# Performance work log

Hardware: AMD Instinct MI355X
Metric: run time of the kernel (lower is better)

The kernel has to match this reference:

```python
"""One inference step of a hybrid diffusion / flow-matching backbone (DEPTH layers).

Layer (shared by context and latent tokens, same weights):
  adaLN modulation  : (shift1, scale1, gate1, shift2, scale2, gate2) = SiLU(cond) @ w_mod + b_mod
                      cond = c (per request) for latent tokens, c_ctx (learned constant) for context tokens
  token-mixing sub-layer (sandwich RMSNorm):
      h = RMSNorm(x) * (1 + scale1) + shift1
      one combined projection h @ w_in -> [qA | kA | vA | qB | kB | vB]
      head group A: 2-D neighbourhood attention (min(8,ROWS) x 16 clamped window, learned 2-D relative bias)
      head group B: grouped-query attention, RMS-normalised q/k, 2-D axial rotary on latent tokens
      latent queries attend in ONE softmax to their latent keys plus all context keys;
      context queries attend only to context keys (no position, no window)
      o = concat(A heads, B heads) @ w_out ; x += gate1 * RMSNorm(o)
  channel sub-layer: gated MLP with centred depthwise width-3 conv between up-projection and SiLU gate
      x += gate2 * RMSNorm(ConvFFN(RMSNorm(x) * (1 + scale2) + shift2))

Inputs:
  x_prompt  (BATCH, SEQ, D_MODEL)          context tokens of new requests
  x_sample  (DEC_BATCH, DEC_SEQ, D_MODEL)  noisy latent tokens (grid of DEC_SEQ//GRID_W rows x GRID_W cols)
  c         (DEC_BATCH, D_MODEL)           conditioning vectors of the denoising requests
  cache_a_k, cache_a_v (DEC_BATCH, DEPTH, N_HEADS_A, PAST_LEN, HEAD_DIM)  cached context keys/values, group A
  cache_b_k, cache_b_v (DEC_BATCH, DEPTH, N_KV_B, PAST_LEN, HEAD_DIM)     cached context keys (q/k-normed)/values, group B
  weights (leading dim DEPTH where per-layer), c_ctx (D_MODEL,)
Outputs (tuple):
  y_prompt  (BATCH, SEQ, D_MODEL)
  y_sample  (DEC_BATCH, DEC_SEQ, D_MODEL)
  state_a_k, state_a_v (BATCH, DEPTH, N_HEADS_A, SEQ, HEAD_DIM)
  state_b_k, state_b_v (BATCH, DEPTH, N_KV_B, SEQ, HEAD_DIM)
"""
import jax, jax.numpy as jnp
from jax import lax

D_MODEL = 2048
BATCH = 32
SEQ = 256
DEPTH = 1
DEC_BATCH = 8
DEC_SEQ = 1024
PAST_LEN = 256

GRID_W = 64
HEAD_DIM = 128
N_HEADS_TOTAL = D_MODEL // HEAD_DIM
N_HEADS_A = N_HEADS_TOTAL // 2
N_HEADS_B = N_HEADS_TOTAL - N_HEADS_A
N_KV_B = max(1, N_HEADS_B // 4)
MIX_WIDTH = N_HEADS_TOTAL * HEAD_DIM
WIN_H = 8
WIN_W = 16
D_FF = 5632
ROPE_THETA = 10000.0
EPS = 1e-6
Q_BLOCK = 128
NEG_INF = -1e30
A_WIDTH = N_HEADS_A * HEAD_DIM
B_Q_WIDTH = N_HEADS_B * HEAD_DIM
B_KV_WIDTH = N_KV_B * HEAD_DIM
IN_COLS = 3 * A_WIDTH + B_Q_WIDTH + 2 * B_KV_WIDTH


def rms_norm(x, g):
    xf = x.astype(jnp.float32)
    y = xf * lax.rsqrt(jnp.mean(xf * xf, axis=-1, keepdims=True) + EPS)
    return (y * g.astype(jnp.float32)).astype(x.dtype)


def modulation(cond, w_mod, b_mod):
    m = jax.nn.silu(cond) @ w_mod + b_mod
    return jnp.split(m, 6, axis=-1)


def split_heads(x, n):
    b, l, _ = x.shape
    return x.reshape(b, l, n, HEAD_DIM).transpose(0, 2, 1, 3)


def merge_heads(x):
    b, n, l, d = x.shape
    return x.transpose(0, 2, 1, 3).reshape(b, l, n * d)


def project(h, w_in):
    qkv = h @ w_in
    qa, ka, va, qb, kb, vb = jnp.split(
        qkv, [A_WIDTH, 2 * A_WIDTH, 3 * A_WIDTH, 3 * A_WIDTH + B_Q_WIDTH,
              3 * A_WIDTH + B_Q_WIDTH + B_KV_WIDTH], axis=-1)
    return (split_heads(qa, N_HEADS_A), split_heads(ka, N_HEADS_A), split_heads(va, N_HEADS_A),
            split_heads(qb, N_HEADS_B), split_heads(kb, N_KV_B), split_heads(vb, N_KV_B))


def rope_2d(x):
    l = x.shape[2]
    t = jnp.arange(l)
    half = HEAD_DIM // 2
    freqs = ROPE_THETA ** (-jnp.arange(0, half, 2, dtype=jnp.float32) / half)
    xf = x.astype(jnp.float32)

    def rot(xh, pos):
        ang = pos.astype(jnp.float32)[:, None] * freqs[None, :]
        cos, sin = jnp.cos(ang), jnp.sin(ang)
        x1, x2 = xh[..., :half // 2], xh[..., half // 2:]
        return jnp.concatenate([x1 * cos - x2 * sin, x2 * cos + x1 * sin], axis=-1)

    out = jnp.concatenate([rot(xf[..., :half], t // GRID_W), rot(xf[..., half:], t % GRID_W)], axis=-1)
    return out.astype(x.dtype)


def attend(q, k, v):
    b, hq, lq, dh = q.shape
    hkv = k.shape[1]
    g = hq // hkv
    nblk = lq // Q_BLOCK
    scale = dh ** -0.5
    qb = q.reshape(b, hkv, g, nblk, Q_BLOCK, dh).transpose(3, 0, 1, 2, 4, 5)

    def block(qi):
        s = jnp.einsum('bkgqd,bkld->bkgql', qi, k).astype(jnp.float32) * scale
        p = jax.nn.softmax(s, axis=-1).astype(v.dtype)
        return jnp.einsum('bkgql,bkld->bkgqd', p, v)

    o = lax.map(block, qb)
    return o.transpose(1, 2, 3, 0, 4, 5).reshape(b, hq, lq, dh)


def neighbourhood_attention(q, k, v, k_ctx, v_ctx, rpb):
    b, h, l, dh = q.shape
    rows = l // GRID_W
    kh = min(WIN_H, rows)
    scale = dh ** -0.5
    r = jnp.arange(rows)
    rs = jnp.clip(r - kh // 2, 0, rows - kh)
    row_idx = rs[:, None] + jnp.arange(kh)[None, :]
    col = jnp.arange(GRID_W)
    cs = jnp.clip(col - WIN_W // 2, 0, GRID_W - WIN_W)
    col_valid = (col[None, :] >= cs[:, None]) & (col[None, :] < cs[:, None] + WIN_W)
    qg = q.reshape(b, h, rows, GRID_W, dh)
    kg = k.reshape(b, h, rows, GRID_W, dh)
    vg = v.reshape(b, h, rows, GRID_W, dh)
    k_rows = kg[:, :, row_idx]
    v_rows = vg[:, :, row_idx]
    roff = row_idx - r[:, None] + WIN_H - 1
    coff = jnp.clip(col[None, :] - col[:, None] + WIN_W - 1, 0, 2 * WIN_W - 2)
    bias = rpb[:, roff[:, None, :, None], coff[None, :, None, :]]
    s_nb = jnp.einsum('bhrqd,bhrikd->bhrqik', qg, k_rows).astype(jnp.float32) * scale
    s_nb = s_nb + bias.astype(jnp.float32)
    s_nb = jnp.where(col_valid[:, None, :], s_nb, NEG_INF)
    s_nb = s_nb.reshape(b, h, rows, GRID_W, kh * GRID_W)
    s_ctx = jnp.einsum('bhrqd,bhcd->bhrqc', qg, k_ctx).astype(jnp.float32) * scale
    p = jax.nn.softmax(jnp.concatenate([s_nb, s_ctx], axis=-1), axis=-1).astype(v.dtype)
    p_nb = p[..., :kh * GRID_W].reshape(b, h, rows, GRID_W, kh, GRID_W)
    p_ctx = p[..., kh * GRID_W:]
    o = (jnp.einsum('bhrqik,bhrikd->bhrqd', p_nb, v_rows)
         + jnp.einsum('bhrqc,bhcd->bhrqd', p_ctx, v_ctx))
    return o.reshape(b, h, l, dh)


def conv_ffn(h, w_up, conv_w, conv_b, w_down):
    u = h @ w_up
    up = jnp.pad(u, ((0, 0), (1, 1), (0, 0)))
    u = up[:, :-2] * conv_w[0] + up[:, 1:-1] * conv_w[1] + up[:, 2:] * conv_w[2] + conv_b
    val, gate = jnp.split(u, 2, axis=-1)
    return (jax.nn.silu(gate) * val) @ w_down


def setup_inputs(seed: int = 0) -> dict:
    key = jax.random.key(seed)
    ks = jax.random.split(key, 24)
    f32 = jnp.float32
    nrm = lambda k, s, sc: jax.random.normal(k, s, f32) * sc
    return {
        "x_prompt": nrm(ks[0], (BATCH, SEQ, D_MODEL), 1.0),
        "x_sample": nrm(ks[1], (DEC_BATCH, DEC_SEQ, D_MODEL), 1.0),
        "c": nrm(ks[2], (DEC_BATCH, D_MODEL), 1.0),
        "cache_a_k": nrm(ks[3], (DEC_BATCH, DEPTH, N_HEADS_A, PAST_LEN, HEAD_DIM), 1.0),
        "cache_a_v": nrm(ks[4], (DEC_BATCH, DEPTH, N_HEADS_A, PAST_LEN, HEAD_DIM), 1.0),
        "cache_b_k": nrm(ks[5], (DEC_BATCH, DEPTH, N_KV_B, PAST_LEN, HEAD_DIM), 1.0),
        "cache_b_v": nrm(ks[6], (DEC_BATCH, DEPTH, N_KV_B, PAST_LEN, HEAD_DIM), 1.0),
        "c_ctx": nrm(ks[7], (D_MODEL,), 1.0),
        "w_mod": nrm(ks[8], (DEPTH, D_MODEL, 6 * D_MODEL), D_MODEL ** -0.5),
        "b_mod": nrm(ks[9], (DEPTH, 6 * D_MODEL), 0.01),
        "g_attn_pre": 1.0 + nrm(ks[10], (DEPTH, D_MODEL), 0.01),
        "g_attn_post": 1.0 + nrm(ks[11], (DEPTH, D_MODEL), 0.01),
        "g_ffn_pre": 1.0 + nrm(ks[12], (DEPTH, D_MODEL), 0.01),
        "g_ffn_post": 1.0 + nrm(ks[13], (DEPTH, D_MODEL), 0.01),
        "w_in": nrm(ks[14], (DEPTH, D_MODEL, IN_COLS), D_MODEL ** -0.5),
        "rpb": nrm(ks[15], (DEPTH, N_HEADS_A, 2 * WIN_H - 1, 2 * WIN_W - 1), 0.1),
        "g_qnorm": 1.0 + nrm(ks[16], (DEPTH, HEAD_DIM), 0.01),
        "g_knorm": 1.0 + nrm(ks[17], (DEPTH, HEAD_DIM), 0.01),
        "w_out": nrm(ks[18], (DEPTH, MIX_WIDTH, D_MODEL), MIX_WIDTH ** -0.5),
        "w_up": nrm(ks[19], (DEPTH, D_MODEL, 2 * D_FF), D_MODEL ** -0.5),
        "conv_w": nrm(ks[20], (DEPTH, 3, 2 * D_FF), 3 ** -0.5),
        "conv_b": nrm(ks[21], (DEPTH, 2 * D_FF), 0.01),
        "w_down": nrm(ks[22], (DEPTH, D_FF, D_MODEL), D_FF ** -0.5),
    }


def reference(x_prompt, x_sample, c, cache_a_k, cache_a_v, cache_b_k, cache_b_v, c_ctx,
              w_mod, b_mod, g_attn_pre, g_attn_post, g_ffn_pre, g_ffn_post, w_in, rpb,
              g_qnorm, g_knorm, w_out, w_up, conv_w, conv_b, w_down):
    xp = x_prompt
    xs = x_sample
    st_ak, st_av, st_bk, st_bv = [], [], [], []
    for l in range(DEPTH):
        sh1, sc1, ga1, sh2, sc2, ga2 = modulation(c_ctx[None, :], w_mod[l], b_mod[l])
        h = rms_norm(xp, g_attn_pre[l]) * (1 + sc1) + sh1
        qa, ka, va, qb, kb, vb = project(h, w_in[l])
        qb = rms_norm(qb, g_qnorm[l])
        kb = rms_norm(kb, g_knorm[l])
        oa = attend(qa, ka, va)
        ob = attend(qb, kb, vb)
        o = jnp.concatenate([merge_heads(oa), merge_heads(ob)], axis=-1) @ w_out[l]
        xp = xp + ga1 * rms_norm(o, g_attn_post[l])
        h = rms_norm(xp, g_ffn_pre[l]) * (1 + sc2) + sh2
        f = conv_ffn(h, w_up[l], conv_w[l], conv_b[l], w_down[l])
        xp = xp + ga2 * rms_norm(f, g_ffn_post[l])
        st_ak.append(ka)
        st_av.append(va)
        st_bk.append(kb)
        st_bv.append(vb)

        sh1, sc1, ga1, sh2, sc2, ga2 = modulation(c[:, None, :], w_mod[l], b_mod[l])
        h = rms_norm(xs, g_attn_pre[l]) * (1 + sc1) + sh1
        qa, ka, va, qb, kb, vb = project(h, w_in[l])
        oa = neighbourhood_attention(qa, ka, va, cache_a_k[:, l], cache_a_v[:, l], rpb[l])
        qb = rope_2d(rms_norm(qb, g_qnorm[l]))
        kb = rope_2d(rms_norm(kb, g_knorm[l]))
        kb_all = jnp.concatenate([cache_b_k[:, l], kb], axis=2)
        vb_all = jnp.concatenate([cache_b_v[:, l], vb], axis=2)
        ob = attend(qb, kb_all, vb_all)
        o = jnp.concatenate([merge_heads(oa), merge_heads(ob)], axis=-1) @ w_out[l]
        xs = xs + ga1 * rms_norm(o, g_attn_post[l])
        h = rms_norm(xs, g_ffn_pre[l]) * (1 + sc2) + sh2
        f = conv_ffn(h, w_up[l], conv_w[l], conv_b[l], w_down[l])
        xs = xs + ga2 * rms_norm(f, g_ffn_post[l])

    state_a_k = jnp.stack(st_ak, axis=1)
    state_a_v = jnp.stack(st_av, axis=1)
    state_b_k = jnp.stack(st_bk, axis=1)
    state_b_v = jnp.stack(st_bv, axis=1)
    return (xp, xs, state_a_k, state_a_v, state_b_k, state_b_v)
```

## Files before the change

kernel.hip:

```cpp
#include <hip/hip_runtime.h>
#include <hip/hip_cooperative_groups.h>
#include <cstdio>
#include <cstdint>
namespace cg = cooperative_groups;

#define LAS __attribute__((address_space(3)))
typedef unsigned short bf16_t;
typedef short bf16x8 __attribute__((ext_vector_type(8)));
typedef short s16x4 __attribute__((ext_vector_type(4)));
typedef float f32x4 __attribute__((ext_vector_type(4)));
typedef float f32x16 __attribute__((ext_vector_type(16)));
typedef unsigned u32x4 __attribute__((ext_vector_type(4)));
typedef unsigned u32x2 __attribute__((ext_vector_type(2)));

constexpr int DM = 2048, MTOK = 16384, NCTX = 8192, DFF = 5632, NUP = 11264, NIN = 4608, NMOD = 12288;
constexpr float EPS = 1e-6f;
constexpr int CHROWS = 4096;

constexpr size_t MiB = 1u << 20;
constexpr size_t WS_MOD = 0, WS_WDN = 1 * MiB, WS_XN = 23 * MiB, WS_WIN = 87 * MiB, WS_WOUT = 105 * MiB, WS_WUP = 113 * MiB;
constexpr size_t WS_CAK = 157 * MiB, WS_CAV = 161 * MiB, WS_CBK = 165 * MiB, WS_CBV = 166 * MiB;
constexpr size_t WS_QA = 167 * MiB, WS_KA = 199 * MiB, WS_VA = 231 * MiB, WS_QB = 263 * MiB, WS_KB = 295 * MiB, WS_VB = 303 * MiB;
constexpr size_t WS_O = 311 * MiB, WS_MODP = 311 * MiB;
constexpr size_t WS_P1 = 167 * MiB;
constexpr size_t WS_ACT = 157 * MiB, WS_U = 333 * MiB, WS_X1 = 341 * MiB;
constexpr size_t WS_P2 = 23 * MiB;
constexpr size_t WS_END = 421 * MiB;

constexpr int LDS_BYTES = 147456, MISC_OFF = 147200;
constexpr size_t WS_CTL = 512 * 1024, CTL_BYTES = 16384;

__device__ __forceinline__ unsigned cvt_pk_bf16(float lo, float hi) { unsigned r; asm volatile("v_cvt_pk_bf16_f32 %0, %1, %2" : "=v"(r) : "v"(lo), "v"(hi)); return r; }
__device__ __forceinline__ float bf_lo(unsigned w) { return __uint_as_float(w << 16); }
__device__ __forceinline__ float bf_hi(unsigned w) { return __uint_as_float(w & 0xffff0000u); }
__device__ __forceinline__ int tid_of(int wave_s) { unsigned z = 0u; asm volatile("" : "+v"(z));
    return wave_s * 64 + (int)__builtin_amdgcn_mbcnt_hi(~0u, __builtin_amdgcn_mbcnt_lo(~0u, z)); }
__device__ __forceinline__ float wave_sum(float v) {
#pragma unroll
    for (int o = 1; o < 64; o <<= 1) v += __shfl_xor(v, o);
    return v;
}


#define XB_TMO      128
#define XB_XCNT(j)  (256  + 64 * (j))
#define XB_XSUB(j)  (1280 + 64 * (j))
#define XB_XGEN(j)  (2304 + 64 * (j))
#define XB_TOP      3328
#define XB_TOPGEN   3392
#define XCD_BAR_WORDS 3456
#define XB_SPIN_CAP (1u << 18)
__device__ __forceinline__ unsigned xb_ld(unsigned* p)              { return __hip_atomic_load(p, __ATOMIC_RELAXED, __HIP_MEMORY_SCOPE_AGENT); }
__device__ __forceinline__ unsigned xb_add(unsigned* p, unsigned v) { return __hip_atomic_fetch_add(p, v, __ATOMIC_RELAXED, __HIP_MEMORY_SCOPE_AGENT); }
__device__ __forceinline__ unsigned xb_xcc_id() { return (unsigned)__builtin_amdgcn_s_getreg((3 << 11) | 20) & 0xFu; }
#define XB_SPIN(cond, bar) do { unsigned _sp = 0; while (cond) { __builtin_amdgcn_s_sleep(1); \
    if ((++_sp & 255u) == 0u) { if (xb_ld(&(bar)[XB_TMO])) break; if (_sp > XB_SPIN_CAP) { atomicAdd(&(bar)[XB_TMO], 1u); break; } } } } while (0)
struct XcdBarrier { unsigned* bar; unsigned x; volatile LAS unsigned* st; };
__device__ __forceinline__ XcdBarrier xcd_barrier_post(unsigned* bar, volatile LAS unsigned* st, int wave_s) {
    XcdBarrier b; b.bar = bar; b.x = xb_xcc_id(); b.st = st;
    if (tid_of(wave_s) == 0) (void)xb_add(&bar[XB_XCNT(b.x)], 1u);
    return b;
}
__device__ __forceinline__ void xcd_barrier_complete(unsigned* bar, unsigned x, unsigned& nloc, unsigned& nx) {
    const unsigned G = gridDim.x * gridDim.y * gridDim.z;
    unsigned sum, cnt, mine, sp = 0u;
    for (;;) {
        sum = 0u; cnt = 0u; mine = 0u;
#pragma unroll
        for (unsigned j = 0; j < 16; ++j) { const unsigned c = xb_ld(&bar[XB_XCNT(j)]); sum += c; cnt += (c > 0u) ? 1u : 0u; mine = (j == x) ? c : mine; }
        if (sum == G) break;
        __builtin_amdgcn_s_sleep(1);
        if ((++sp & 255u) == 0u) { if (xb_ld(&bar[XB_TMO])) break; if (sp > XB_SPIN_CAP) { atomicAdd(&bar[XB_TMO], 1u); break; } }
    }
    nloc = mine > 0u ? mine : 1u; nx = cnt > 0u ? cnt : 1u;
}
__device__ __forceinline__ void xcd_barrier(const XcdBarrier& b, int wave_s) {
    asm volatile("s_waitcnt vmcnt(0)" ::: "memory");
    __syncthreads();
    if (tid_of(wave_s) == 0) {
        unsigned* bar = b.bar;
        __builtin_amdgcn_s_waitcnt(0);
        unsigned nloc = b.st[0], nx = b.st[1];
        if (nloc == 0u) { xcd_barrier_complete(bar, b.x, nloc, nx); b.st[0] = nloc; b.st[1] = nx; }
        const unsigned old = xb_add(&bar[XB_XSUB(b.x)], 1u);
        const unsigned gen = old / nloc;
        if (old + 1u == (gen + 1u) * nloc) {
            __builtin_amdgcn_fence(__ATOMIC_RELEASE, "agent");
            asm volatile("s_waitcnt vmcnt(0)" ::: "memory");
// ... 40 lines not shown
    r.x = (unsigned)__builtin_amdgcn_ds_bpermute(src4, (int)w.x); r.y = (unsigned)__builtin_amdgcn_ds_bpermute(src4, (int)w.y);
    r.z = (unsigned)__builtin_amdgcn_ds_bpermute(src4, (int)w.z); r.w = (unsigned)__builtin_amdgcn_ds_bpermute(src4, (int)w.w);
    return r;
}
struct EpiF32 {
    static constexpr bool PERM = false, AFTER_DRAIN = false;
    float* C; int ldc;
    __device__ __forceinline__ void operator()(const f32x4 (&acc)[2][2][4][2], const Unit& u, int wr, int wc, int fr, int fq) const {
        const int row0 = u.pm * BM + wr * 64 + fr, col0 = u.pn * BM + wc * 32 + 4 * fq;
#pragma unroll
        for (int ai = 0; ai < 2; ++ai)
#pragma unroll
            for (int m = 0; m < 4; ++m) { float* rowp = C + (size_t)(row0 + ai * HALF + m * 16) * ldc + col0;
#pragma unroll
                for (int bj = 0; bj < 2; ++bj)
#pragma unroll
                    for (int n = 0; n < 2; ++n) *(f32x4*)(rowp + bj * HALF + n * 16) = acc[ai][bj][m][n]; }
    }
};
struct EpiBf16 {
    static constexpr bool PERM = true, AFTER_DRAIN = false;
    bf16_t* O; int ldc;
    __device__ __forceinline__ void operator()(const f32x4 (&acc)[2][2][4][2], const Unit& u, int wr, int wc, int fr, int fq) const {
        const int ln = fr + 16 * fq, r4 = ln >> 2, c4 = ln & 3, src4 = 4 * (16 * c4 + r4);
        const int row0 = u.pm * BM + wr * 64 + r4, col0 = u.pn * BM + wc * 32 + 8 * c4;
#pragma unroll
        for (int ai = 0; ai < 2; ++ai)
#pragma unroll
            for (int m = 0; m < 4; ++m) { bf16_t* rowp = O + (size_t)(row0 + ai * HALF + m * 16) * ldc + col0;
#pragma unroll
                for (int bj = 0; bj < 2; ++bj) { const f32x4 v0 = acc[ai][bj][m][0], v1 = acc[ai][bj][m][1];
                    u32x4 w; w.x = cvt_pk_bf16(v0[0], v0[1]); w.y = cvt_pk_bf16(v0[2], v0[3]); w.z = cvt_pk_bf16(v1[0], v1[1]); w.w = cvt_pk_bf16(v1[2], v1[3]);
                    *(u32x4*)(rowp + bj * HALF) = quad_xpose(w, src4); } }
    }
};
struct EpiQKV {
    static constexpr bool PERM = true, AFTER_DRAIN = false;
    bf16_t *QA, *KA, *VA, *QB, *KB, *VB; float *sak, *sav, *sbv;
    __device__ __forceinline__ void operator()(const f32x4 (&acc)[2][2][4][2], const Unit& u, int wr, int wc, int fr, int fq) const {
        const int pn = u.pn, pm = u.pm;
        bf16_t* buf; int H, h0; float* st = nullptr;
        if (pn < 4) { buf = QA; H = 8; h0 = 2 * pn; }
        else if (pn < 8) { buf = KA; H = 8; h0 = 2 * (pn - 4); st = sak; }
        else if (pn < 12) { buf = VA; H = 8; h0 = 2 * (pn - 8); st = sav; }
        else if (pn < 16) { buf = QB; H = 8; h0 = 2 * (pn - 12); }
        else if (pn == 16) { buf = KB; H = 2; h0 = 0; }
        else { buf = VB; H = 2; h0 = 0; st = sbv; }
        const bool ctx = pm < 32;
        int b, t0, L; size_t reg;
        if (ctx) { b = pm; t0 = 0; L = 256; reg = 0; } else { b = (pm - 32) >> 2; t0 = ((pm - 32) & 3) * 256; L = 1024; reg = (size_t)NCTX * H * 128; }
#pragma unroll
        for (int bj = 0; bj < 2; ++bj) {
            const int h = h0 + bj;
            const int ln = fr + 16 * fq, r4 = ln >> 2, c4 = ln & 3, src4 = 4 * (16 * c4 + r4);
            bf16_t* base = buf + reg + ((size_t)(b * H + h) * L + t0) * 128 + wc * 32 + 8 * c4;
            float* sbase = st + ((size_t)(b * H + h) * 256) * 128 + wc * 32 + 8 * fq;
#pragma unroll
            for (int ai = 0; ai < 2; ++ai)
#pragma unroll
                for (int m = 0; m < 4; ++m) {
                    const int t = ai * HALF + wr * 64 + m * 16 + fr;
                    const f32x4 v0 = acc[ai][bj][m][0], v1 = acc[ai][bj][m][1];
                    u32x4 w; w.x = cvt_pk_bf16(v0[0], v0[1]); w.y = cvt_pk_bf16(v0[2], v0[3]); w.z = cvt_pk_bf16(v1[0], v1[1]); w.w = cvt_pk_bf16(v1[2], v1[3]);
                    *(u32x4*)(base + (size_t)(t - fr + r4) * 128) = quad_xpose(w, src4);
                    if (ctx && st) { *(f32x4*)(sbase + (size_t)t * 128) = v0; *(f32x4*)(sbase + (size_t)t * 128 + 4) = v1; }
                    asm volatile("" ::: "memory");
                }
        }
    }
};


template <int CTRL> __device__ __forceinline__ float dppf(float old, float src) {
    return __builtin_bit_cast(float, __builtin_amdgcn_update_dpp(__builtin_bit_cast(int, old), __builtin_bit_cast(int, src), CTRL, 0xF, 0xF, false));
}
struct EpiConv {
    static constexpr bool PERM = true, AFTER_DRAIN = false;
    bf16_t* ACT; float* HB; const float* cw; const float* cb; LAS float* H;
    __device__ __forceinline__ void operator()(const f32x4 (&acc)[2][2][4][2], const Unit& u, int wr, int wc, int fr, int fq) const {
        const int pm = u.pm, pn = u.pn;
        const int cl = 32 * wc + 8 * fq, j0 = 128 * pn + cl;
#pragma unroll
        for (int ai = 0; ai < 2; ++ai) { const int blk = ai * 2 + wr;
            if (fr == 0) {
#pragma unroll
                for (int bj = 0; bj < 2; ++bj)
#pragma unroll
                    for (int n = 0; n < 2; ++n) *(LAS f32x4*)(H + ((blk * 2 + 0) * 2 + bj) * 128 + cl + 4 * n) = acc[ai][bj][0][n]; }
            if (fr == 15) {
#pragma unroll
                for (int bj = 0; bj < 2; ++bj)
#pragma unroll
                    for (int n = 0; n < 2; ++n) *(LAS f32x4*)(H + ((blk * 2 + 1) * 2 + bj) * 128 + cl + 4 * n) = acc[ai][bj][3][n]; } }
        if (pm >= 32) { const int lt = pm - 32;
            if (wr == 0 && fr < 2) {
#pragma unroll
                for (int bj = 0; bj < 2; ++bj)
#pragma unroll
                    for (int n = 0; n < 2; ++n) *(f32x4*)(HB + ((size_t)((lt * 4 + fr) * 2 + bj)) * DFF + j0 + 4 * n) = acc[0][bj][0][n]; }
            if (wr == 1 && fr >= 14) {
#pragma unroll
                for (int bj = 0; bj < 2; ++bj)
#pragma unroll
                    for (int n = 0; n < 2; ++n) *(f32x4*)(HB + ((size_t)((lt * 4 + fr - 12) * 2 + bj)) * DFF + j0 + 4 * n) = acc[1][bj][3][n]; } }
        asm volatile("s_waitcnt lgkmcnt(0)" ::: "memory"); __builtin_amdgcn_s_barrier(); asm volatile("" ::: "memory");
        u32x2 keep[2][4];
        const int ln = fr + 16 * fq, r4 = ln >> 2, c4 = ln & 3, src4 = 4 * (16 * c4 + r4);
#pragma unroll
        for (int n = 0; n < 2; ++n) {
            f32x4 w[3][2], bs[2];
#pragma unroll
            for (int bj = 0; bj < 2; ++bj) { bs[bj] = *(const f32x4*)(cb + bj * DFF + j0 + 4 * n);
#pragma unroll
                for (int k = 0; k < 3; ++k) w[k][bj] = *(const f32x4*)(cw + (size_t)k * NUP + bj * DFF + j0 + 4 * n); }
#pragma unroll
            for (int ai = 0; ai < 2; ++ai) { const int blk = ai * 2 + wr;
                f32x4 hu[2], hd[2];
// ... 151 lines not shown
#pragma unroll
  for (int r = 0; r < 16; ++r) p1[r] = fmaf(p1[r], C, mnC);
#pragma unroll
  for (int r = 0; r < 16; ++r) p0[r] = __builtin_amdgcn_exp2f(p0[r]);
}
__device__ __forceinline__ void finishSM(f32x16& p0, f32x16& p1, float alpha, float& l_reg, bf16x8& pa0, bf16x8& pa1, bf16x8& pa2, bf16x8& pa3) {
#pragma unroll
  for (int r = 0; r < 16; ++r) p1[r] = __builtin_amdgcn_exp2f(p1[r]);
  float ps = 0;
#pragma unroll
  for (int r = 0; r < 16; ++r) ps += p0[r];
#pragma unroll
  for (int r = 0; r < 16; ++r) ps += p1[r];
  { auto rr = __builtin_amdgcn_permlane32_swap(__float_as_uint(ps), __float_as_uint(ps), false, false);
    ps = __uint_as_float(rr[0]) + __uint_as_float(rr[1]); }
  l_reg = l_reg * alpha + ps;
#define PK4(P, BASE, OUT) do { unsigned a0 = cvtpk(P[BASE + 0], P[BASE + 1]), a1 = cvtpk(P[BASE + 2], P[BASE + 3]);   \
    unsigned b0 = cvtpk(P[BASE + 4], P[BASE + 5]), b1 = cvtpk(P[BASE + 6], P[BASE + 7]);                              \
    auto r0 = __builtin_amdgcn_permlane32_swap(a0, b0, false, false); auto r1 = __builtin_amdgcn_permlane32_swap(a1, b1, false, false); \
    u32x4 w = {r0[0], r1[0], r0[1], r1[1]}; OUT = *reinterpret_cast<bf16x8*>(&w); } while (0)
  PK4(p0, 0, pa0); PK4(p0, 8, pa1); PK4(p1, 0, pa2); PK4(p1, 8, pa3);
#undef PK4
}
__device__ __forceinline__ void qkt(f32x16& p0, f32x16& p1, const char* Ks, const bf16x8* qr, int r32, int hi) {
  p0 = f32x16{}; p1 = f32x16{};
#pragma unroll
  for (int d0 = 0; d0 < 8; ++d0) { int cb = (d0 * 16 + hi * 8) * 2;
    bf16x8 b0 = *reinterpret_cast<const bf16x8*>(Ks + KSWZ(r32, cb));
    bf16x8 b1 = *reinterpret_cast<const bf16x8*>(Ks + KSWZ(32 + r32, cb));
    p0 = __builtin_amdgcn_mfma_f32_32x32x16_bf16(b0, qr[d0], p0, 0, 0, 0);
    p1 = __builtin_amdgcn_mfma_f32_32x32x16_bf16(b1, qr[d0], p1, 0, 0, 0); }
}
__device__ __forceinline__ int v_st(int k, int c) { const int kk = (k & ~0xC) | ((k & 4) << 1) | ((k & 8) >> 1); return ((kk >> 3) * 4 + (c >> 5)) * 512 + ((kk & 7) * 32 + (c & 31)) * 2; }
__device__ __forceinline__ int v_rd_base(int lane) { return ((lane & 3) << 3) | (((lane >> 2) & 3) << 6) | (((lane >> 4) & 1) << 5) | (((lane >> 5) & 1) << 8); }
constexpr int v_rd_off(int d0, int ks, int half) { return d0 * 512 + ks * 4096 + half * 2048; }
template <int OFF> __device__ __forceinline__ s16x4 tr_read(int vb) {
  s16x4 r; asm volatile("ds_read_b64_tr_b16 %0, %1 offset:%2" : "=&v"(r) : "v"(vb), "i"(OFF) : "memory"); return r;
}
template <int D0> __device__ __forceinline__ void pv_one(f32x16& od, int vb, bf16x8 pa0, bf16x8 pa1, bf16x8 pa2, bf16x8 pa3) {
  const s16x4 l0 = tr_read<v_rd_off(D0, 0, 0)>(vb), h0 = tr_read<v_rd_off(D0, 0, 1)>(vb), l1 = tr_read<v_rd_off(D0, 1, 0)>(vb), h1 = tr_read<v_rd_off(D0, 1, 1)>(vb);
  const s16x4 l2 = tr_read<v_rd_off(D0, 2, 0)>(vb), h2 = tr_read<v_rd_off(D0, 2, 1)>(vb), l3 = tr_read<v_rd_off(D0, 3, 0)>(vb), h3 = tr_read<v_rd_off(D0, 3, 1)>(vb);
  asm volatile("s_waitcnt lgkmcnt(0)" ::: "memory"); SBAR();
#define PK(L, H) (bf16x8){L[0], L[1], L[2], L[3], H[0], H[1], H[2], H[3]}
  od = __builtin_amdgcn_mfma_f32_32x32x16_bf16(pa0, PK(l0, h0), od, 0, 0, 0);
  od = __builtin_amdgcn_mfma_f32_32x32x16_bf16(pa1, PK(l1, h1), od, 0, 0, 0);
  od = __builtin_amdgcn_mfma_f32_32x32x16_bf16(pa2, PK(l2, h2), od, 0, 0, 0);
  od = __builtin_amdgcn_mfma_f32_32x32x16_bf16(pa3, PK(l3, h3), od, 0, 0, 0);
#undef PK
}
__device__ __forceinline__ void pv_d0(f32x16* o, int vb, bf16x8 pa0, bf16x8 pa1, bf16x8 pa2, bf16x8 pa3) {
  pv_one<0>(o[0], vb, pa0, pa1, pa2, pa3); pv_one<1>(o[1], vb, pa0, pa1, pa2, pa3); pv_one<2>(o[2], vb, pa0, pa1, pa2, pa3); pv_one<3>(o[3], vb, pa0, pa1, pa2, pa3);
}

template <bool NB>
__device__ __forceinline__ void attn_body(const bf16_t* __restrict__ Qb, const bf16_t* __restrict__ K0, const bf16_t* __restrict__ V0, int nt0,
                                          const bf16_t* __restrict__ K1, const bf16_t* __restrict__ V1, int NT,
                                          bf16_t* __restrict__ Ob, char* lds, int nb_r0, int nb_krlo, int wave_s) {
  const int tid = tid_of(wave_s);
  const int wid = wave_s, lane = tid & 63, r32 = lane & 31, hi = lane >> 5;
  char* V_lds = lds; char* K_lds = lds + 2 * SHM_V;
  float* ws = (float*)(lds + 2 * SHM_V + 2 * SHM_K) + wid * 64; float* li_l = ws; float* al_l = ws + 32;
  float m_reg = -1e30f, l_reg = 0; f32x16 o[4] = {}; bf16x8 qr[8];
  const bf16_t* Qw = Qb + (size_t)(wid * QBLK + r32) * D + hi * 8;
#pragma unroll
  for (int d0 = 0; d0 < 8; ++d0) qr[d0] = ld8(Qw + d0 * 16);
  const int sr = tid >> 4, sc = (tid & 15) * 8, vst0 = v_st(sr, sc), vst1 = v_st(32 + sr, sc);
  const int vb0 = (int)(uintptr_t)V_lds + v_rd_base(lane);
  const int nq_r = nb_r0 + (wid >> 1), nq_c = 32 * (wid & 1) + r32;
  const int nrs = min(max(nq_r - 4, 0), 8), ncs = min(max(nq_c - 8, 0), 48);
  const float* btab = (const float*)(lds + BIAS_OFF) + 64 + 15 - nq_c + 4 * hi;
  struct { bf16x8 vs0, vs1, ks0, ks1; } sr_[2];
#define KPTR(j) ((j) < nt0 ? K0 + (size_t)(j) * (KVBLK * D) : K1 + (size_t)((j) - nt0) * (KVBLK * D))
#define VPTR(j) ((j) < nt0 ? V0 + (size_t)(j) * (KVBLK * D) : V1 + (size_t)((j) - nt0) * (KVBLK * D))
#define SLOAD(i, j) do { const bf16_t* kp_ = KPTR(j); const bf16_t* vp_ = VPTR(j); \
    sr_[i].vs0 = ld8(vp_ + sr * D + sc); sr_[i].vs1 = ld8(vp_ + (32 + sr) * D + sc); \
    sr_[i].ks0 = ld8(kp_ + sr * D + sc); sr_[i].ks1 = ld8(kp_ + (32 + sr) * D + sc); } while (0)
#define SWRITE(b, i) do { *(bf16x8*)(V_lds + (b) * SHM_V + vst0) = sr_[i].vs0;          \
    *(bf16x8*)(V_lds + (b) * SHM_V + vst1) = sr_[i].vs1; int kc = sc * 2;               \
    *(bf16x8*)(K_lds + (b) * SHM_K + KSWZ(sr, kc)) = sr_[i].ks0;                       \
    *(bf16x8*)(K_lds + (b) * SHM_K + KSWZ(32 + sr, kc)) = sr_[i].ks1; } while (0)
#define SWAIT() asm volatile("s_waitcnt vmcnt(4)" ::: "memory")
#define RESC(a) do { if (__any((a) < 1.f)) { if (hi == 0) al_l[r32] = (a); asm volatile("s_waitcnt lgkmcnt(0)" ::: "memory"); \
    _Pragma("unroll") for (int d = 0; d < 4; ++d) _Pragma("unroll") for (int r = 0; r < 16; ++r) o[d][r] *= al_l[crow(r, hi)]; } } while (0)
#define NBMASK(P0, P1, j) do { if (NB && (j) >= 4) { const int kr_ = nb_krlo + (j) - 4; \
    if ((unsigned)(kr_ - nrs) >= 8u) { _Pragma("unroll") for (int r = 0; r < 16; ++r) { P0[r] = -1e30f; P1[r] = -1e30f; } } \
    else { const float* tb_ = btab + (kr_ - nq_r + 7) * 31; const int kb_ = 4 * hi - ncs; \
      _Pragma("unroll") for (int r = 0; r < 16; ++r) { const int c0_ = (r & 3) + 8 * (r >> 2); \
        P0[r] = ((unsigned)(kb_ + c0_) < 16u) ? P0[r] + tb_[c0_] : -1e30f; \
        P1[r] = ((unsigned)(kb_ + c0_ + 32) < 16u) ? P1[r] + tb_[c0_ + 32] : -1e30f; } } } } while (0)
  f32x16 pA0, pA1, pB0, pB1; float mnA, mnB, alA, alB; bf16x8 pa0, pa1, pa2, pa3;
  constexpr int SE = 0, SO = 1;
  SLOAD(SE, 0); asm volatile("s_waitcnt vmcnt(0)" ::: "memory"); SWRITE(0, SE); __syncthreads();
  qkt(pA0, pA1, K_lds, qr, r32, hi); partialSM(pA0, pA1, m_reg, mnA, alA);
  SLOAD(SO, 1); if (2 < NT) SLOAD(SE, 2);
  SWAIT(); SWRITE(1, SO); __syncthreads();
  for (int j = 1; j + 1 < NT; j += 2) {
    SBAR(); qkt(pB0, pB1, K_lds + SHM_K, qr, r32, hi);
    finishSM(pA0, pA1, alA, l_reg, pa0, pa1, pa2, pa3); SBAR();
    SLOAD(SO, j + 2); SBAR();
    pv_d0(o, vb0, pa0, pa1, pa2, pa3); NBMASK(pB0, pB1, j); partialSM(pB0, pB1, m_reg, mnB, alB);
    __syncthreads(); SWAIT(); SWRITE(0, SE);
    RESC(alB); __syncthreads();
    SBAR(); qkt(pA0, pA1, K_lds, qr, r32, hi);
    finishSM(pB0, pB1, alB, l_reg, pa0, pa1, pa2, pa3); SBAR();
    if (j + 3 < NT) SLOAD(SE, j + 3); SBAR();
    pv_d0(o, vb0 + SHM_V, pa0, pa1, pa2, pa3); NBMASK(pA0, pA1, j + 1); partialSM(pA0, pA1, m_reg, mnA, alA);
    __syncthreads(); SWAIT(); SWRITE(1, SO);
    RESC(alA); __syncthreads();
  }
  SBAR(); qkt(pB0, pB1, K_lds + SHM_K, qr, r32, hi);
  finishSM(pA0, pA1, alA, l_reg, pa0, pa1, pa2, pa3); SBAR();
  pv_d0(o, vb0, pa0, pa1, pa2, pa3); NBMASK(pB0, pB1, NT - 1); partialSM(pB0, pB1, m_reg, mnB, alB);
  __syncthreads(); RESC(alB);
  finishSM(pB0, pB1, alB, l_reg, pa0, pa1, pa2, pa3); SBAR();
  pv_d0(o, vb0 + SHM_V, pa0, pa1, pa2, pa3);
  if (hi == 0) li_l[r32] = l_reg; asm volatile("s_waitcnt lgkmcnt(0)" ::: "memory");
  float rli[16];
#pragma unroll
// ... 158 lines not shown
            __syncthreads();
            if (ch + G < 256) {
                for (int idx = tid; idx < 9 * 2048; idx += 512) { const int j = idx >> 11, k = idx & 2047; const float c = (j == 0) ? c_ctx[k] : cvec[(j - 1) * 2048 + k];
                    cs[k * 9 + j] = c / (1.f + __expf(-c)); }
                __syncthreads();
            }
        }
        LAS float* scr = (LAS float*)(ldsl + wave * 8448);
        constexpr int I_IN = 32 * 144, I_OUT = 32 * 64;
        for (int it = gwi; it < I_IN + I_OUT; it += NGW) {
            if (it < I_IN) transpose_item<false>(w_in, DM, NIN, WIN, scr, it, lane);
            else transpose_item<false>(w_out, DM, DM, WOUT, scr, it - I_IN, lane);
        }
        {
            constexpr int NA8 = 8 * 8 * 256 * 128 / 8, NB8 = 8 * 2 * 256 * 128 / 8;
            for (int i = bx * 512 + tid; i < 2 * NA8 + 2 * NB8; i += G * 512) {
                const float* src; bf16_t* dst; int j = i;
                if (j < NA8) { src = cache_a_k; dst = CAK; } else if ((j -= NA8) < NA8) { src = cache_a_v; dst = CAV; }
                else if ((j -= NA8) < NB8) { src = cache_b_k; dst = CBK; } else { j -= NB8; src = cache_b_v; dst = CBV; }
                const f32x4 a = *(const f32x4*)(src + (size_t)j * 8), b = *(const f32x4*)(src + (size_t)j * 8 + 4);
                u32x4 w; w.x = cvt_pk_bf16(a[0], a[1]); w.y = cvt_pk_bf16(a[2], a[3]); w.z = cvt_pk_bf16(b[0], b[1]); w.w = cvt_pk_bf16(b[2], b[3]);
                *(u32x4*)(dst + (size_t)j * 8) = w;
            }
        }
    }
    SEAM(0);
    if (IN(2)) {
        PHASE_IDS
        for (int m = 2 * gw; m < MTOK; m += 2 * NGW) {
            const float* xr = (m < NCTX) ? x_prompt + (size_t)m * DM : x_sample + (size_t)(m - NCTX) * DM;
            const float* md = MOD + (size_t)((m < NCTX) ? 0 : 1 + ((m - NCTX) >> 10)) * NMOD;
            f32x4 v[2][8]; float ss[2] = {0.f, 0.f};
#pragma unroll
            for (int r2 = 0; r2 < 2; ++r2)
#pragma unroll
                for (int i = 0; i < 8; ++i) v[r2][i] = *(const f32x4*)(xr + (size_t)r2 * DM + 4 * lane + 256 * i);
#pragma unroll
            for (int r2 = 0; r2 < 2; ++r2)
#pragma unroll
                for (int i = 0; i < 8; ++i) ss[r2] += (v[r2][i][0] * v[r2][i][0] + v[r2][i][1] * v[r2][i][1]) + (v[r2][i][2] * v[r2][i][2] + v[r2][i][3] * v[r2][i][3]);
            const float rstd0 = rsqrtf(wave_sum(ss[0]) * (1.f / DM) + EPS), rstd1 = rsqrtf(wave_sum(ss[1]) * (1.f / DM) + EPS);
            bf16_t* orow = XN + (size_t)m * DM;
#pragma unroll
            for (int i = 0; i < 8; ++i) { const int c = 4 * lane + 256 * i;
                const f32x4 g = *(const f32x4*)(g_attn_pre + c), sh = *(const f32x4*)(md + c), sc = *(const f32x4*)(md + 2048 + c);
                const f32x4 gs = g * (sc + 1.f);
                const f32x4 r0 = v[0][i] * rstd0 * gs + sh, r1 = v[1][i] * rstd1 * gs + sh;
                u32x2 w0, w1; w0.x = cvt_pk_bf16(r0[0], r0[1]); w0.y = cvt_pk_bf16(r0[2], r0[3]); w1.x = cvt_pk_bf16(r1[0], r1[1]); w1.y = cvt_pk_bf16(r1[2], r1[3]);
                *(u32x2*)(orow + c) = w0; *(u32x2*)(orow + DM + c) = w1; }
        }
    }
    SEAM(2);
    if (IN(3)) {
        PHASE_IDS
        pg8::Gemm g{XN, WIN, MTOK, NIN, DM}; pg8::StaticOrder S; S.init(MTOK, NIN, G, bx);
        pg8::EpiQKV E{QA, KA, VA, QB, KB, VB, st_ak, st_av, st_bv};
        const int hb = G >> 1;
        if (bx >= hb) {
            LAS float* scr = (LAS float*)(ldsl + wave * 8448);
            constexpr int I_UP = 32 * 352, I_DN = 88 * 64;
            for (int it = wave * (G - hb) + (bx - hb); it < I_UP + I_DN; it += 8 * (G - hb)) {
                if (it < I_UP) transpose_item<true>(w_up, DM, NUP, WUP, scr, it, lane);
                else transpose_item<false>(w_down, DFF, DM, WDN, scr, it - I_UP, lane);
            }
            __syncthreads();
        }
        pg8::gemm_phase<pg8::EpiQKV, pg8::StaticOrder, true>(ldsl, g, S, E, wave_s);
    }
    SEAM(3);
    if (IN(4)) {
        PHASE_IDS
        const int vs = lane >> 3, part = lane & 7, hsel = part >> 2;
        const int ib = 16 * (part & 1);
        const float sgn = (part & 2) ? 1.f : -1.f;
        constexpr int NIQ = MTOK * 8 / 8, NIK = MTOK * 2 / 8;
        for (int itv = gw; itv < NIQ + NIK; itv += NGW) {
            const bool isq = itv < NIQ; const int H = isq ? 8 : 2;
            const int vv = (isq ? itv : itv - NIQ) * 8 + vs;
            bf16_t* p = (isq ? QB : KB) + (size_t)vv * 128 + 16 * part;
            const float* gp = (isq ? g_qnorm : g_knorm) + 16 * part;
            const u32x4 w0 = *(const u32x4*)p, w1 = *(const u32x4*)(p + 8);
            float e[16];
#pragma unroll
            for (int q = 0; q < 4; ++q) { e[2 * q] = bf_lo(w0[q]); e[2 * q + 1] = bf_hi(w0[q]); e[8 + 2 * q] = bf_lo(w1[q]); e[8 + 2 * q + 1] = bf_hi(w1[q]); }
            float ss = 0.f;
#pragma unroll
            for (int j = 0; j < 16; ++j) ss += e[j] * e[j];
            ss += __shfl_xor(ss, 1); ss += __shfl_xor(ss, 2); ss += __shfl_xor(ss, 4);
            const float rstd = rsqrtf(ss * (1.f / 128.f) + EPS);
#pragma unroll
            for (int q = 0; q < 4; ++q) { const f32x4 g = *(const f32x4*)(gp + 4 * q);
#pragma unroll
                for (int t = 0; t < 4; ++t) e[4 * q + t] *= rstd * g[t]; }
            const int nctxv = NCTX * H;
            if (vv >= nctxv) {
                const int t = (vv - nctxv) & 1023; const float pos = (float)(hsel ? (t & 63) : (t >> 6));
#pragma unroll
                for (int j = 0; j < 16; ++j) {
                    const float other = __shfl_xor(e[j], 2);
                    float rev = pos * (exp2f(-(float)(ib + j) * (13.287712379549449f / 32.f)) * 0.15915494309189535f); rev -= floorf(rev);
                    const float sn = __builtin_amdgcn_sinf(rev), cn = __builtin_amdgcn_cosf(rev);
                    e[j] = e[j] * cn + sgn * other * sn;
                }
            } else if (!isq) {
                float* sp = st_bk + (size_t)vv * 128 + 16 * part;
#pragma unroll
                for (int q = 0; q < 4; ++q) *(f32x4*)(sp + 4 * q) = (f32x4){e[4 * q], e[4 * q + 1], e[4 * q + 2], e[4 * q + 3]};
            }
            u32x4 o0, o1;
#pragma unroll
            for (int q = 0; q < 4; ++q) { o0[q] = cvt_pk_bf16(e[2 * q], e[2 * q + 1]); o1[q] = cvt_pk_bf16(e[8 + 2 * q], e[8 + 2 * q + 1]); }
            *(u32x4*)p = o0; *(u32x4*)(p + 8) = o1;
        }
    }
    SEAM(4);
    if (IN(5)) {
        PHASE_IDS
        char* al = (char*)lds;
#ifndef AT_MASK
#define AT_MASK 15
#endif
        if (AT_MASK & 1) for (int u0 = bx; u0 < 256; u0 += G) { const int u = (G == 256) ? ((u0 & 7) * 32 + (u0 >> 3)) : u0;
                const int b = u >> 3, h = u & 7; const size_t off = ((size_t)(b * 8 + h) * 256) * 128;
                att::attn_body<false>(QA + off, KA + off, VA + off, 4, KA + off, VA + off, 4, OB + (size_t)(b * 256) * DM + h * 128, al, 0, 0, wave_s);
                __syncthreads();
        }
        if (AT_MASK & 2) for (int u0 = bx; u0 < 256; u0 += G) { const int u = (G == 256) ? ((u0 & 7) * 32 + (u0 >> 3)) : u0;
                const int b = u >> 3, qh = u & 7, kvh = qh >> 2; const size_t qoff = ((size_t)(b * 8 + qh) * 256) * 128, koff = ((size_t)(b * 2 + kvh) * 256) * 128;
                att::attn_body<false>(QB + qoff, KB + koff, VB + koff, 4, KB + koff, VB + koff, 4, OB + (size_t)(b * 256) * DM + 1024 + qh * 128, al, 0, 0, wave_s);
                __syncthreads();
        }
        if (AT_MASK & 4) for (int u0 = bx; u0 < 256; u0 += G) { const int u = (G == 256) ? ((u0 & 7) * 32 + (u0 >> 3)) : u0;
                const int b = u >> 5, qh = (u >> 2) & 7, qb = u & 3, kvh = qh >> 2;
                const size_t qoff = (size_t)NCTX * 8 * 128 + ((size_t)(b * 8 + qh) * 1024 + qb * 256) * 128;
                const size_t coff = ((size_t)(b * 2 + kvh) * 256) * 128, koff = (size_t)NCTX * 2 * 128 + ((size_t)(b * 2 + kvh) * 1024) * 128;
                att::attn_body<false>(QB + qoff, CBK + coff, CBV + coff, 4, KB + koff, VB + koff, 20, OB + (size_t)(NCTX + b * 1024 + qb * 256) * DM + 1024 + qh * 128, al, 0, 0, wave_s);
                __syncthreads();
        }
        if (AT_MASK & 8) for (int u0 = bx; u0 < 256; u0 += G) { const int u = (G == 256) ? ((u0 & 7) * 32 + (u0 >> 3)) : u0;
                const int b = u >> 5, h = (u >> 2) & 7, qb = u & 3;
                float* bt = (float*)(al + att::BIAS_OFF);
                for (int i = tid; i < att::BIAS_FLOATS; i += 512) { const int k = i - 64; bt[i] = (k >= 0 && k < 465) ? rpb[h * 465 + k] * (1.f / att::SCALE) : 0.f; }
                const int krlo = (qb == 0 || qb == 1) ? 0 : (qb == 2 ? 4 : 8), nrows = (qb == 0 || qb == 3) ? 8 : 12;
                const size_t qoff = (size_t)NCTX * 8 * 128 + ((size_t)(b * 8 + h) * 1024 + qb * 256) * 128;
                const size_t coff = ((size_t)(b * 8 + h) * 256) * 128, koff = (size_t)NCTX * 8 * 128 + ((size_t)(b * 8 + h) * 1024 + krlo * 64) * 128;
                att::attn_body<true>(QA + qoff, CAK + coff, CAV + coff, 4, KA + koff, VA + koff, 4 + nrows, OB + (size_t)(NCTX + b * 1024 + qb * 256) * DM + h * 128, al, qb * 4, krlo, wave_s);
                __syncthreads();
        }
    }
    SEAM(5);
    if (IN(6)) {
        pg8::Gemm g{OB, WOUT, MTOK, DM, DM}; pg8::StaticOrder S; S.init(MTOK, DM, G, bx);
        pg8::EpiBf16 E{P1, DM};
        pg8::gemm_phase<pg8::EpiBf16, pg8::StaticOrder, true>(ldsl, g, S, E, wave_s);
    }
    SEAM(6);
    if (IN(7)) {
        PHASE_IDS
        for (int m = 2 * gw; m < MTOK; m += 2 * NGW) {
            const float* xr = (m < NCTX) ? x_prompt + (size_t)m * DM : x_sample + (size_t)(m - NCTX) * DM;
            const float* md = MOD + (size_t)((m < NCTX) ? 0 : 1 + ((m - NCTX) >> 10)) * NMOD;
            const bf16_t* pr = P1 + (size_t)m * DM;
            float v[2][4][8]; float ss[2] = {0.f, 0.f};
            u32x4 pw[2][4];
#pragma unroll
            for (int r2 = 0; r2 < 2; ++r2)
#pragma unroll
                for (int i = 0; i < 4; ++i) pw[r2][i] = *(const u32x4*)(pr + (size_t)r2 * DM + 8 * lane + 512 * i);
#pragma unroll
            for (int r2 = 0; r2 < 2; ++r2)
#pragma unroll
                for (int i = 0; i < 4; ++i)
#pragma unroll
                    for (int q = 0; q < 4; ++q) { const float lo_ = bf_lo(pw[r2][i][q]), hi_ = bf_hi(pw[r2][i][q]); v[r2][i][2 * q] = lo_; v[r2][i][2 * q + 1] = hi_; ss[r2] += lo_ * lo_ + hi_ * hi_; }
            float rstd[2]; rstd[0] = rsqrtf(wave_sum(ss[0]) * (1.f / DM) + EPS); rstd[1] = rsqrtf(wave_sum(ss[1]) * (1.f / DM) + EPS);
            float ss2[2] = {0.f, 0.f};
#pragma unroll
            for (int i = 0; i < 4; ++i) { const int c = 8 * lane + 512 * i;
                float gg[8];
#pragma unroll
                for (int h2 = 0; h2 < 2; ++h2) {
                    const f32x4 g = *(const f32x4*)(g_attn_post + c + 4 * h2), ga = *(const f32x4*)(md + 4096 + c + 4 * h2);
#pragma unroll
                    for (int e = 0; e < 4; ++e) gg[4 * h2 + e] = g[e] * ga[e]; }
#pragma unroll
                for (int r2 = 0; r2 < 2; ++r2) {
                    const f32x4 xa = *(const f32x4*)(xr + (size_t)r2 * DM + c), xb = *(const f32x4*)(xr + (size_t)r2 * DM + c + 4);
                    float r[8];
#pragma unroll
                    for (int e = 0; e < 8; ++e) { r[e] = (e < 4 ? xa[e & 3] : xb[e & 3]) + gg[e] * (v[r2][i][e] * rstd[r2]); v[r2][i][e] = r[e]; ss2[r2] += r[e] * r[e]; }
                    u32x4 w; w.x = cvt_pk_bf16(r[0], r[1]); w.y = cvt_pk_bf16(r[2], r[3]); w.z = cvt_pk_bf16(r[4], r[5]); w.w = cvt_pk_bf16(r[6], r[7]);
                    *(u32x4*)(X1B + (size_t)(m + r2) * DM + c) = w; } }
            float rs2[2]; rs2[0] = rsqrtf(wave_sum(ss2[0]) * (1.f / DM) + EPS); rs2[1] = rsqrtf(wave_sum(ss2[1]) * (1.f / DM) + EPS);
// ... 169 lines not shown
```

Before: 1.721 ms.

## Fuse group-B query RMSNorm and 2-D rotary into attention Q load

The separate pass that normalised and rotated the group-B queries now processes only keys. The query RMSNorm and axial rotary are applied in registers inside the attention kernel when Q is loaded, which removes a read-modify-write pass over the large QB buffer. The QKV epilogue now writes the accumulator quad directly instead of applying a transposed quad permutation, and tid_of plus PHASE_IDS placement are adjusted. The store layout change has to match what downstream readers expect, or the output is wrong.

```diff
diff --git a/kernel.hip b/kernel.hip
--- a/kernel.hip
+++ b/kernel.hip
@@ -33,7 +33,7 @@
 __device__ __forceinline__ unsigned cvt_pk_bf16(float lo, float hi) { unsigned r; asm volatile("v_cvt_pk_bf16_f32 %0, %1, %2" : "=v"(r) : "v"(lo), "v"(hi)); return r; }
 __device__ __forceinline__ float bf_lo(unsigned w) { return __uint_as_float(w << 16); }
 __device__ __forceinline__ float bf_hi(unsigned w) { return __uint_as_float(w & 0xffff0000u); }
-__device__ __forceinline__ int tid_of(int wave_s) { unsigned z = 0u; asm volatile("" : "+v"(z));
+__device__ __forceinline__ int tid_of(int wave_s) { unsigned z; asm volatile("v_mov_b32 %0, 0" : "=v"(z) :: "memory");
     return wave_s * 64 + (int)__builtin_amdgcn_mbcnt_hi(~0u, __builtin_amdgcn_mbcnt_lo(~0u, z)); }
 __device__ __forceinline__ float wave_sum(float v) {
 #pragma unroll
@@ -180,8 +180,7 @@
 #pragma unroll
         for (int bj = 0; bj < 2; ++bj) {
             const int h = h0 + bj;
-            const int ln = fr + 16 * fq, r4 = ln >> 2, c4 = ln & 3, src4 = 4 * (16 * c4 + r4);
-            bf16_t* base = buf + reg + ((size_t)(b * H + h) * L + t0) * 128 + wc * 32 + 8 * c4;
+            bf16_t* base = buf + reg + ((size_t)(b * H + h) * L + t0) * 128 + wc * 32 + 8 * fq;
             float* sbase = st + ((size_t)(b * H + h) * 256) * 128 + wc * 32 + 8 * fq;
 #pragma unroll
             for (int ai = 0; ai < 2; ++ai)
@@ -190,7 +189,7 @@
                     const int t = ai * HALF + wr * 64 + m * 16 + fr;
                     const f32x4 v0 = acc[ai][bj][m][0], v1 = acc[ai][bj][m][1];
                     u32x4 w; w.x = cvt_pk_bf16(v0[0], v0[1]); w.y = cvt_pk_bf16(v0[2], v0[3]); w.z = cvt_pk_bf16(v1[0], v1[1]); w.w = cvt_pk_bf16(v1[2], v1[3]);
-                    *(u32x4*)(base + (size_t)(t - fr + r4) * 128) = quad_xpose(w, src4);
+                    *(u32x4*)(base + (size_t)t * 128) = w;
                     if (ctx && st) { *(f32x4*)(sbase + (size_t)t * 128) = v0; *(f32x4*)(sbase + (size_t)t * 128 + 4) = v1; }
                     asm volatile("" ::: "memory");
                 }
@@ -448,10 +447,11 @@
   pv_one<0>(o[0], vb, pa0, pa1, pa2, pa3); pv_one<1>(o[1], vb, pa0, pa1, pa2, pa3); pv_one<2>(o[2], vb, pa0, pa1, pa2, pa3); pv_one<3>(o[3], vb, pa0, pa1, pa2, pa3);
 }
 
-template <bool NB>
+template <bool NB, int QN = 0>
 __device__ __forceinline__ void attn_body(const bf16_t* __restrict__ Qb, const bf16_t* __restrict__ K0, const bf16_t* __restrict__ V0, int nt0,
                                           const bf16_t* __restrict__ K1, const bf16_t* __restrict__ V1, int NT,
-                                          bf16_t* __restrict__ Ob, char* lds, int nb_r0, int nb_krlo, int wave_s) {
+                                          bf16_t* __restrict__ Ob, char* lds, int nb_r0, int nb_krlo, int wave_s,
+                                          const float* __restrict__ gq = nullptr, int tpos0 = 0) {
   const int tid = tid_of(wave_s);
   const int wid = wave_s, lane = tid & 63, r32 = lane & 31, hi = lane >> 5;
   char* V_lds = lds; char* K_lds = lds + 2 * SHM_V;
@@ -460,6 +460,37 @@
   const bf16_t* Qw = Qb + (size_t)(wid * QBLK + r32) * D + hi * 8;
 #pragma unroll
   for (int d0 = 0; d0 < 8; ++d0) qr[d0] = ld8(Qw + d0 * 16);
+  if constexpr (QN != 0) {
+    float qf[8][8]; float ss = 0.f;
+#pragma unroll
+    for (int d0 = 0; d0 < 8; ++d0) { const u32x4 w = __builtin_bit_cast(u32x4, qr[d0]);
+      qf[d0][0] = bf_lo(w.x); qf[d0][1] = bf_hi(w.x); qf[d0][2] = bf_lo(w.y); qf[d0][3] = bf_hi(w.y); qf[d0][4] = bf_lo(w.z); qf[d0][5] = bf_hi(w.z); qf[d0][6] = bf_lo(w.w); qf[d0][7] = bf_hi(w.w);
+#pragma unroll
+      for (int e = 0; e < 8; ++e) ss += qf[d0][e] * qf[d0][e]; }
+    ss += __shfl_xor(ss, 32);
+    const float rstd = rsqrtf(ss * (1.f / 128.f) + EPS);
+#pragma unroll
+    for (int d0 = 0; d0 < 8; ++d0) { const f32x4 g0 = *(const f32x4*)(gq + d0 * 16 + hi * 8), g1 = *(const f32x4*)(gq + d0 * 16 + hi * 8 + 4);
+#pragma unroll
+      for (int e = 0; e < 4; ++e) { qf[d0][e] *= rstd * g0[e]; qf[d0][4 + e] *= rstd * g1[e]; } }
+    if constexpr (QN == 2) {
+      const int tq = tpos0 + wid * QBLK + r32;
+#pragma unroll
+      for (int dh = 0; dh < 2; ++dh)
+#pragma unroll
+        for (int e = 0; e < 8; ++e) {
+          const float fr_ = __builtin_amdgcn_exp2f(-(float)(dh * 16 + hi * 8 + e) * (13.287712379549449f / 32.f)) * 0.15915494309189535f;
+#pragma unroll
+          for (int H = 0; H < 2; ++H) {
+            float rev = (float)(H ? (tq & 63) : (tq >> 6)) * fr_; rev -= floorf(rev);
+            const float sn = __builtin_amdgcn_sinf(rev), cn = __builtin_amdgcn_cosf(rev);
+            const float x1 = qf[4 * H + dh][e], x2 = qf[4 * H + dh + 2][e];
+            qf[4 * H + dh][e] = x1 * cn - x2 * sn; qf[4 * H + dh + 2][e] = x2 * cn + x1 * sn; } }
+    }
+#pragma unroll
+    for (int d0 = 0; d0 < 8; ++d0) { u32x4 w; w.x = cvtpk(qf[d0][0], qf[d0][1]); w.y = cvtpk(qf[d0][2], qf[d0][3]); w.z = cvtpk(qf[d0][4], qf[d0][5]); w.w = cvtpk(qf[d0][6], qf[d0][7]);
+      qr[d0] = __builtin_bit_cast(bf16x8, w); }
+  }
   const int sr = tid >> 4, sc = (tid & 15) * 8, vst0 = v_st(sr, sc), vst1 = v_st(32 + sr, sc);
   const int vb0 = (int)(uintptr_t)V_lds + v_rd_base(lane);
   const int nq_r = nb_r0 + (wid >> 1), nq_c = 32 * (wid & 1) + r32;
@@ -724,11 +755,11 @@
     }
     SEAM(2);
     if (IN(3)) {
-        PHASE_IDS
         pg8::Gemm g{XN, WIN, MTOK, NIN, DM}; pg8::StaticOrder S; S.init(MTOK, NIN, G, bx);
         pg8::EpiQKV E{QA, KA, VA, QB, KB, VB, st_ak, st_av, st_bv};
         const int hb = G >> 1;
         if (bx >= hb) {
+            PHASE_IDS
             LAS float* scr = (LAS float*)(ldsl + wave * 8448);
             constexpr int I_UP = 32 * 352, I_DN = 88 * 64;
             for (int it = wave * (G - hb) + (bx - hb); it < I_UP + I_DN; it += 8 * (G - hb)) {
@@ -746,7 +777,7 @@
         const int ib = 16 * (part & 1);
         const float sgn = (part & 2) ? 1.f : -1.f;
         constexpr int NIQ = MTOK * 8 / 8, NIK = MTOK * 2 / 8;
-        for (int itv = gw; itv < NIQ + NIK; itv += NGW) {
+        for (int itv = NIQ + gw; itv < NIQ + NIK; itv += NGW) {
             const bool isq = itv < NIQ; const int H = isq ? 8 : 2;
             const int vv = (isq ? itv : itv - NIQ) * 8 + vs;
             bf16_t* p = (isq ? QB : KB) + (size_t)vv * 128 + 16 * part;
@@ -787,7 +818,6 @@
     }
     SEAM(4);
     if (IN(5)) {
-        PHASE_IDS
         char* al = (char*)lds;
 #ifndef AT_MASK
 #define AT_MASK 15
@@ -799,18 +829,19 @@
         }
         if (AT_MASK & 2) for (int u0 = bx; u0 < 256; u0 += G) { const int u = (G == 256) ? ((u0 & 7) * 32 + (u0 >> 3)) : u0;
                 const int b = u >> 3, qh = u & 7, kvh = qh >> 2; const size_t qoff = ((size_t)(b * 8 + qh) * 256) * 128, koff = ((size_t)(b * 2 + kvh) * 256) * 128;
-                att::attn_body<false>(QB + qoff, KB + koff, VB + koff, 4, KB + koff, VB + koff, 4, OB + (size_t)(b * 256) * DM + 1024 + qh * 128, al, 0, 0, wave_s);
+                att::attn_body<false, 1>(QB + qoff, KB + koff, VB + koff, 4, KB + koff, VB + koff, 4, OB + (size_t)(b * 256) * DM + 1024 + qh * 128, al, 0, 0, wave_s, g_qnorm, 0);
                 __syncthreads();
         }
         if (AT_MASK & 4) for (int u0 = bx; u0 < 256; u0 += G) { const int u = (G == 256) ? ((u0 & 7) * 32 + (u0 >> 3)) : u0;
                 const int b = u >> 5, qh = (u >> 2) & 7, qb = u & 3, kvh = qh >> 2;
                 const size_t qoff = (size_t)NCTX * 8 * 128 + ((size_t)(b * 8 + qh) * 1024 + qb * 256) * 128;
                 const size_t coff = ((size_t)(b * 2 + kvh) * 256) * 128, koff = (size_t)NCTX * 2 * 128 + ((size_t)(b * 2 + kvh) * 1024) * 128;
-                att::attn_body<false>(QB + qoff, CBK + coff, CBV + coff, 4, KB + koff, VB + koff, 20, OB + (size_t)(NCTX + b * 1024 + qb * 256) * DM + 1024 + qh * 128, al, 0, 0, wave_s);
+                att::attn_body<false, 2>(QB + qoff, CBK + coff, CBV + coff, 4, KB + koff, VB + koff, 20, OB + (size_t)(NCTX + b * 1024 + qb * 256) * DM + 1024 + qh * 128, al, 0, 0, wave_s, g_qnorm, qb * 256);
                 __syncthreads();
         }
         if (AT_MASK & 8) for (int u0 = bx; u0 < 256; u0 += G) { const int u = (G == 256) ? ((u0 & 7) * 32 + (u0 >> 3)) : u0;
                 const int b = u >> 5, h = (u >> 2) & 7, qb = u & 3;
+                PHASE_IDS
                 float* bt = (float*)(al + att::BIAS_OFF);
                 for (int i = tid; i < att::BIAS_FLOATS; i += 512) { const int k = i - 64; bt[i] = (k >= 0 && k < 465) ? rpb[h * 465 + k] * (1.f / att::SCALE) : 0.f; }
                 const int krlo = (qb == 0 || qb == 1) ? 0 : (qb == 2 ? 4 : 8), nrows = (qb == 0 || qb == 3) ? 8 : 12;
```

Result: no change. 1.717 ms (-0.3%).
